# Kernel tuning notes

Hardware: AMD Instinct MI355X
Metric: run time of the kernel (lower is better)

The kernel has to match this reference:

```python
import math
import jax, jax.numpy as jnp
from jax import lax

D_MODEL = 2048
BATCH = 4
SEQ = 2048
DEPTH = 2
DEC_BATCH = 128
DEC_SEQ = 8

MIX_WIDTH = D_MODEL
M_WIDTH = MIX_WIDTH // 2
M_HEADS = 4
M_DK = M_WIDTH // M_HEADS
M_DV = M_WIDTH // M_HEADS
S_WIDTH = MIX_WIDTH - M_WIDTH
S_HEADDIM = 64
S_HEADS = S_WIDTH // S_HEADDIM
S_GROUPS = 2
S_STATE = 128
S_CONV = 4
S_CONV_DIM = S_WIDTH + 2 * S_GROUPS * S_STATE
D_FF = ((8 * D_MODEL) // 3 + 127) // 128 * 128
FFN_CONV = 3
CHUNK = 64
ALPHA = (2 * DEPTH) ** 0.25
BETA = (8 * DEPTH) ** -0.25
LN_EPS = 1e-5
GN_EPS = 1e-6
SPLIT_SIZES = (M_WIDTH, M_WIDTH, M_WIDTH, M_WIDTH, M_HEADS, M_HEADS, S_WIDTH, S_CONV_DIM, S_HEADS)
IN_DIM = M_WIDTH * 4 + M_HEADS * 2 + S_WIDTH + S_CONV_DIM + S_HEADS


def split_columns(u, sizes):
    idx = []
    acc = 0
    for s in sizes[:-1]:
        acc += s
        idx.append(acc)
    return jnp.split(u, idx, axis=-1)


def layer_norm(x, g, b):
    xf = x.astype(jnp.float32)
    mu = jnp.mean(xf, axis=-1, keepdims=True)
    var = jnp.mean(jnp.square(xf - mu), axis=-1, keepdims=True)
    return ((xf - mu) * lax.rsqrt(var + LN_EPS) * g + b).astype(x.dtype)


def causal_dwconv(xp, w, bias):
    K = w.shape[0]
    T = xp.shape[1] - K + 1
    out = xp[:, 0:T] * w[0]
    for j in range(1, K):
        out = out + xp[:, j:j + T] * w[j]
    return out + bias


def chunk_len(T):
    return CHUNK if T % CHUNK == 0 else T


def to_chunks(a, L):
    B, T = a.shape[0], a.shape[1]
    return jnp.moveaxis(a.reshape((B, T // L, L) + a.shape[2:]), 1, 0)


def from_chunks(a):
    nc, B, L = a.shape[0], a.shape[1], a.shape[2]
    return jnp.moveaxis(a, 0, 1).reshape((B, nc * L) + a.shape[3:])


def mlstm_chunk(carry, inp):
    C, n, m = carry
    q, k, v, ig, lf = inp
    L = q.shape[1]
    causal = jnp.tril(jnp.ones((L, L), dtype=bool))[None, :, :, None]
    b = jnp.cumsum(lf, axis=1)
    log_w = jnp.where(causal, b[:, :, None, :] - b[:, None, :, :] + ig[:, None, :, :], -jnp.inf)
    log_inter = b + m[:, None, :]
    m_t = jnp.maximum(log_inter, jnp.max(log_w, axis=2))
    w_intra = jnp.exp(log_w - m_t[:, :, None, :])
    w_inter = jnp.exp(log_inter - m_t)
    s = jnp.einsum('bthd,bshd->btsh', q, k) * w_intra
    num = jnp.einsum('btsh,bshe->bthe', s, v) + w_inter[..., None] * jnp.einsum('bthd,bhde->bthe', q, C)
    den = jnp.sum(s, axis=2) + w_inter * jnp.einsum('bthd,bhd->bth', q, n)
    h = num / jnp.maximum(jnp.abs(den), jnp.exp(-m_t))[..., None]
    m_end = m_t[:, -1]
    w_end = jnp.exp(b[:, -1:, :] - b + ig - m_end[:, None, :])
    decay = jnp.exp(b[:, -1] + m - m_end)
    C_new = decay[..., None, None] * C + jnp.einsum('bsh,bshd,bshe->bhde', w_end, k, v)
    n_new = decay[..., None] * n + jnp.einsum('bsh,bshd->bhd', w_end, k)
    return (C_new, n_new, m_end), h


def mlstm_mixer(q, k, v, o_pre, i_pre, f_pre, b_i, b_f, norm_w, C0, n0, m0):
    f32 = jnp.float32
    B, T = q.shape[0], q.shape[1]
    q = q.reshape(B, T, M_HEADS, M_DK).astype(f32)
    k = k.reshape(B, T, M_HEADS, M_DK).astype(f32) * (M_DK ** -0.5)
    v = v.reshape(B, T, M_HEADS, M_DV).astype(f32)
    ig = (i_pre + b_i).astype(f32)
    lf = jax.nn.log_sigmoid((f_pre + b_f).astype(f32))
    L = chunk_len(T)
    xs = (to_chunks(q, L), to_chunks(k, L), to_chunks(v, L), to_chunks(ig, L), to_chunks(lf, L))
    (C, n, m), h = lax.scan(mlstm_chunk, (C0.astype(f32), n0.astype(f32), m0.astype(f32)), xs)
    h = from_chunks(h)
    mu = jnp.mean(h, axis=-1, keepdims=True)
    var = jnp.mean(jnp.square(h - mu), axis=-1, keepdims=True)
    hn = ((h - mu) * lax.rsqrt(var + GN_EPS)).reshape(B, T, M_WIDTH) * norm_w.astype(f32)
    out = hn * jax.nn.sigmoid(o_pre.astype(f32))
    return out, C, n, m


def ssd_chunk(S, inp):
    xs, dt, a, Bm, Cm = inp
    L = xs.shape[1]
    causal = jnp.tril(jnp.ones((L, L), dtype=bool))[None, :, :, None, None]
    b = jnp.cumsum(a, axis=1)
    decay = jnp.exp(jnp.where(causal, b[:, :, None] - b[:, None], -jnp.inf))
    cb = jnp.einsum('btgn,bsgn->btsg', Cm, Bm)
    mw = cb[..., None] * decay * dt[:, None]
    y = jnp.einsum('btsgh,bsghp->btghp', mw, xs) + jnp.exp(b)[..., None] * jnp.einsum('btgn,bghpn->btghp', Cm, S)
    w_end = jnp.exp(b[:, -1:] - b) * dt
    S_new = jnp.exp(b[:, -1])[..., None, None] * S + jnp.einsum('bsgh,bsgn,bsghp->bghpn', w_end, Bm, xs)
    return S_new, y


def ssd_mixer(z, xbc, dt_pre, conv_w, conv_b, dt_bias, A_log, D_skip, norm_w, S0, conv0):
    f32 = jnp.float32
    B, T = z.shape[0], z.shape[1]
    HG = S_HEADS // S_GROUPS
    xp = jnp.concatenate([conv0.astype(xbc.dtype), xbc], axis=1)
    conv_new = xp[:, -(S_CONV - 1):]
    xbc = jax.nn.silu(causal_dwconv(xp, conv_w, conv_b)).astype(f32)
    xs, Bm, Cm = jnp.split(xbc, [S_WIDTH, S_WIDTH + S_GROUPS * S_STATE], axis=-1)
    xs = xs.reshape(B, T, S_GROUPS, HG, S_HEADDIM)
    Bm = Bm.reshape(B, T, S_GROUPS, S_STATE)
    Cm = Cm.reshape(B, T, S_GROUPS, S_STATE)
    dt = jax.nn.softplus(dt_pre.astype(f32) + dt_bias.astype(f32)).reshape(B, T, S_GROUPS, HG)
    A = -jnp.exp(A_log.astype(f32)).reshape(S_GROUPS, HG)
    a = dt * A
    L = chunk_len(T)
    S0 = S0.astype(f32).reshape(B, S_GROUPS, HG, S_HEADDIM, S_STATE)
    inp = (to_chunks(xs, L), to_chunks(dt, L), to_chunks(a, L), to_chunks(Bm, L), to_chunks(Cm, L))
    S, y = lax.scan(ssd_chunk, S0, inp)
    y = from_chunks(y) + D_skip.astype(f32).reshape(S_GROUPS, HG)[..., None] * xs
    g = (y.reshape(B, T, S_WIDTH) * jax.nn.silu(z.astype(f32))).reshape(B, T, S_GROUPS, S_WIDTH // S_GROUPS)
    g = g * lax.rsqrt(jnp.mean(jnp.square(g), axis=-1, keepdims=True) + GN_EPS)
    out = g.reshape(B, T, S_WIDTH) * norm_w.astype(f32)
    return out, S.reshape(B, S_HEADS, S_HEADDIM, S_STATE), conv_new


def conv_ffn(x, w_up, conv_w, conv_b, w_down, buf):
    up = x @ w_up
    xp = jnp.concatenate([buf.astype(up.dtype), up], axis=1)
    buf_new = xp[:, -(FFN_CONV - 1):]
    c = causal_dwconv(xp, conv_w, conv_b)
    g, val = jnp.split(c, 2, axis=-1)
    return (jax.nn.silu(g) * val) @ w_down, buf_new


def layer(x, st, p):
    C0, n0, m0, S0, sconv0, fconv0 = st
    (w_in, b_i, b_f, m_norm_w, s_conv_w, s_conv_b, dt_bias, A_log, D_skip, s_norm_w, w_out,
     ln1_g, ln1_b, w_up, f_conv_w, f_conv_b, w_down, ln2_g, ln2_b) = p
    u = x @ w_in
    q, k, v, o_pre, i_pre, f_pre, z, xbc, dt_pre = split_columns(u, SPLIT_SIZES)
    h_m, C, n, m = mlstm_mixer(q, k, v, o_pre, i_pre, f_pre, b_i, b_f, m_norm_w, C0, n0, m0)
    h_s, S, sconv = ssd_mixer(z, xbc, dt_pre, s_conv_w, s_conv_b, dt_bias, A_log, D_skip, s_norm_w, S0, sconv0)
    mix = jnp.concatenate([h_m, h_s], axis=-1).astype(x.dtype) @ w_out
    x = layer_norm(ALPHA * x + mix, ln1_g, ln1_b)
    f, fconv = conv_ffn(x, w_up, f_conv_w, f_conv_b, w_down, fconv0)
    x = layer_norm(ALPHA * x + f, ln2_g, ln2_b)
    return x, (C, n, m, S, sconv, fconv)


def trunk(x, states, params):
    new = [[] for _ in states]
    for l in range(DEPTH):
        st_l = tuple(s[l] for s in states)
        p_l = tuple(w[l] for w in params)
        x, ns = layer(x, st_l, p_l)
        for j in range(len(ns)):
            new[j].append(ns[j])
    return x, tuple(jnp.stack(a, axis=0) for a in new)


def setup_inputs(seed: int = 0) -> dict:
    key = jax.random.key(seed)
    ks = iter(jax.random.split(key, 40))
    f32 = jnp.float32

    def nrm(shape, scale):
        return scale * jax.random.normal(next(ks), shape, f32)

    x_prompt = nrm((BATCH, SEQ, D_MODEL), 1.0)
    x_sample = nrm((DEC_BATCH, DEC_SEQ, D_MODEL), 1.0)
    state_mlstm_C = nrm((DEPTH, DEC_BATCH, M_HEADS, M_DK, M_DV), 0.5)
    state_mlstm_n = nrm((DEPTH, DEC_BATCH, M_HEADS, M_DK), 0.5)
    state_mlstm_m = nrm((DEPTH, DEC_BATCH, M_HEADS), 1.0)
    state_ssm = nrm((DEPTH, DEC_BATCH, S_HEADS, S_HEADDIM, S_STATE), 0.5)
    state_ssm_conv = nrm((DEPTH, DEC_BATCH, S_CONV - 1, S_CONV_DIM), 1.0)
    state_ffn_conv = nrm((DEPTH, DEC_BATCH, FFN_CONV - 1, 2 * D_FF), 1.0)
    w_in = nrm((DEPTH, D_MODEL, IN_DIM), D_MODEL ** -0.5)
    mlstm_b_i = nrm((DEPTH, M_HEADS), 0.1)
    mlstm_b_f = jnp.linspace(3.0, 6.0, M_HEADS, dtype=f32)[None, :] + nrm((DEPTH, M_HEADS), 0.1)
    mlstm_norm_w = 1.0 + nrm((DEPTH, M_WIDTH), 0.02)
    ssm_conv_w = nrm((DEPTH, S_CONV, S_CONV_DIM), S_CONV ** -0.5)
    ssm_conv_b = nrm((DEPTH, S_CONV_DIM), 0.02)
    dt0 = jnp.exp(jax.random.uniform(next(ks), (DEPTH, S_HEADS), f32, math.log(1e-3), math.log(1e-1)))
    ssm_dt_bias = dt0 + jnp.log(-jnp.expm1(-dt0))
    ssm_A_log = jnp.log(jax.random.uniform(next(ks), (DEPTH, S_HEADS), f32, 1.0, 16.0))
    ssm_D = 1.0 + nrm((DEPTH, S_HEADS), 0.1)
    ssm_norm_w = 1.0 + nrm((DEPTH, S_WIDTH), 0.02)
    w_out = nrm((DEPTH, MIX_WIDTH, D_MODEL), BETA * MIX_WIDTH ** -0.5)
    ln1_g = 1.0 + nrm((DEPTH, D_MODEL), 0.02)
    ln1_b = nrm((DEPTH, D_MODEL), 0.02)
    ffn_w_up = nrm((DEPTH, D_MODEL, 2 * D_FF), D_MODEL ** -0.5)
    ffn_conv_w = nrm((DEPTH, FFN_CONV, 2 * D_FF), FFN_CONV ** -0.5)
    ffn_conv_b = nrm((DEPTH, 2 * D_FF), 0.02)
    ffn_w_down = nrm((DEPTH, D_FF, D_MODEL), BETA * D_FF ** -0.5)
    ln2_g = 1.0 + nrm((DEPTH, D_MODEL), 0.02)
    ln2_b = nrm((DEPTH, D_MODEL), 0.02)
    return {'x_prompt': x_prompt, 'x_sample': x_sample,
            'state_mlstm_C': state_mlstm_C, 'state_mlstm_n': state_mlstm_n, 'state_mlstm_m': state_mlstm_m,
            'state_ssm': state_ssm, 'state_ssm_conv': state_ssm_conv, 'state_ffn_conv': state_ffn_conv,
            'w_in': w_in, 'mlstm_b_i': mlstm_b_i, 'mlstm_b_f': mlstm_b_f, 'mlstm_norm_w': mlstm_norm_w,
            'ssm_conv_w': ssm_conv_w, 'ssm_conv_b': ssm_conv_b, 'ssm_dt_bias': ssm_dt_bias,
# ... rest of the reference not shown
```

## Files before the change

kernel.hip:

```cpp
#include <hip/hip_runtime.h>
#include <hip/hip_cooperative_groups.h>
#include <cstdio>
namespace cg = cooperative_groups;

#ifndef MK_MULTI
#define MK_MULTI 0
#endif
#ifndef PROBE_REP
#define PROBE_REP -99
#endif
#ifndef PROBE_SYNCS
#define PROBE_SYNCS 0
#endif

#define DEV __device__ __forceinline__
#define LAS __attribute__((address_space(3)))
typedef unsigned short bf16_t;
typedef short bf16x8 __attribute__((ext_vector_type(8)));
typedef float f32x4 __attribute__((ext_vector_type(4)));
typedef float f32x2 __attribute__((ext_vector_type(2)));
typedef unsigned u32x4 __attribute__((ext_vector_type(4)));
typedef unsigned u32x2 __attribute__((ext_vector_type(2)));

constexpr int D = 2048, NPR = 8192, NSM = 1024, NTOK = 9216, INP = 6912, IN_DIM = 6680, DFF = 5504, DFF2 = 11008;
// ... 258 lines not shown
#undef PG8_BAR
#undef PG8_SCHED
}
}

DEV int win_srccol(int n) { return n < 4096 ? n : (n < 6656 ? n + 8 : (n < 6664 ? n - 2560 : (n < 6680 ? n : -1))); }
DEV void transpose_tile(const float* __restrict__ src, int srcN, bf16_t* __restrict__ dst, int K, int n0, int k0, int mode, float* tile) {
    int tid_ = threadIdx.x; asm volatile("" : "+v"(tid_)); const int tid = tid_;
    f32x4 v[4];
#pragma unroll
    for (int i = 0; i < 4; ++i) {
        const int kk = (tid >> 5) + 16 * i, nn4 = (tid & 31) * 4, n = n0 + nn4;
        const int sc = mode ? win_srccol(n) : n;
        v[i] = (f32x4){0.f, 0.f, 0.f, 0.f};
        if (sc >= 0) v[i] = __builtin_nontemporal_load((const f32x4*)(src + (size_t)(k0 + kk) * srcN + sc));
        if (mode && n >= 1024 && n < 2048) v[i] = v[i] * 0.0625f;
    }
#pragma unroll
    for (int i = 0; i < 4; ++i) {
        const int kk = (tid >> 5) + 16 * i, nn4 = (tid & 31) * 4;
        tile[kk * 129 + nn4 + 0] = v[i][0]; tile[kk * 129 + nn4 + 1] = v[i][1]; tile[kk * 129 + nn4 + 2] = v[i][2]; tile[kk * 129 + nn4 + 3] = v[i][3];
    }
    __syncthreads();
#pragma unroll
    for (int i = 0; i < 2; ++i) {
        const int ch = tid + 512 * i, nn = ch >> 3, kk8 = (ch & 7) * 8;
        u32x4 w;
        w.x = pk2(tile[(kk8 + 0) * 129 + nn], tile[(kk8 + 1) * 129 + nn]); w.y = pk2(tile[(kk8 + 2) * 129 + nn], tile[(kk8 + 3) * 129 + nn]);
        w.z = pk2(tile[(kk8 + 4) * 129 + nn], tile[(kk8 + 5) * 129 + nn]); w.w = pk2(tile[(kk8 + 6) * 129 + nn], tile[(kk8 + 7) * 129 + nn]);
        *(u32x4*)(dst + (size_t)(n0 + nn) * K + k0 + kk8) = w;
    }
    __syncthreads();
}
DEV void phase_prologue(const P& p, unsigned char* lds) {
    float* tile = (float*)lds;
    constexpr int T_WIN = (INP / 128) * (D / 64), T_WOUT = (D / 128) * (D / 64), T_WUP = (DFF2 / 128) * (D / 64), T_WDN = (D / 128) * (DFF / 64);
    constexpr int T_L = T_WIN + T_WOUT + T_WUP + T_WDN, T_X = NTOK * D / 4096;
    const int total = 2 * T_L + T_X;
    for (int u = blockIdx.x; u < total; u += gridDim.x) {
        if (u < 2 * T_L) {
            const int l = u / T_L; int r = u % T_L;
            if (r < T_WIN) { const int nt = r / (D / 64), kt = r % (D / 64);
                transpose_tile(p.w_in + (size_t)l * D * IN_DIM, IN_DIM, (bf16_t*)(p.ws + WS_WIN) + (size_t)l * INP * D, D, nt * 128, kt * 64, 1, tile); }
            else if ((r -= T_WIN) < T_WOUT) { const int nt = r / (D / 64), kt = r % (D / 64);
                transpose_tile(p.w_out + (size_t)l * D * D, D, (bf16_t*)(p.ws + WS_WOUT) + (size_t)l * D * D, D, nt * 128, kt * 64, 0, tile); }
            else if ((r -= T_WOUT) < T_WUP) { const int nt = r / (D / 64), kt = r % (D / 64);
                transpose_tile(p.w_up + (size_t)l * D * DFF2, DFF2, (bf16_t*)(p.ws + WS_WUP) + (size_t)l * DFF2 * D, D, nt * 128, kt * 64, 0, tile); }
            else { r -= T_WUP; const int nt = r / (DFF / 64), kt = r % (DFF / 64);
                transpose_tile(p.w_down + (size_t)l * DFF * D, D, (bf16_t*)(p.ws + WS_WDN) + (size_t)l * D * DFF, DFF, nt * 128, kt * 64, 0, tile); }
        } else {
            const size_t e = (size_t)(u - 2 * T_L) * 4096 + threadIdx.x * 8;
            const float* s = e < (size_t)NPR * D ? p.x_prompt + e : p.x_sample + (e - (size_t)NPR * D);
            const f32x4 a = *(const f32x4*)s, b = *(const f32x4*)(s + 4);
            u32x4 w; w.x = pk2(a[0], a[1]); w.y = pk2(a[2], a[3]); w.z = pk2(b[0], b[1]); w.w = pk2(b[2], b[3]);
            *(u32x4*)((bf16_t*)(p.ws + WS_XB) + e) = w;
        }
    }
}

DEV void mlstm_local(const P& p, int l, int unit, unsigned char* lds) {
    const int bh = unit >> 5, c = unit & 31, b = bh >> 2, h = bh & 3;
    int tid_ = threadIdx.x; asm volatile("" : "+v"(tid_)); const int tid = tid_, lane = tid & 63, w = tid >> 6, fr = lane & 15, fq = lane >> 4;
    const bf16_t* U = (const bf16_t*)(p.ws + WS_U) + (size_t)(b * 2048 + c * 64) * INP;
    float* wsh = (float*)lds;
    bf16_t* KW = (bf16_t*)(lds + 1024);
    bf16_t* V = KW + 64 * 272;
    float* gstat = (float*)(p.ws + WS_GSTAT);
    if (w == 0) {
        const float ig = bf2f(U[(size_t)lane * INP + UIG + h]) + p.b_i[l * 4 + h];
        const float lf = logsigf_(bf2f(U[(size_t)lane * INP + UFG + h]) + p.b_f[l * 4 + h]);
        const float bs = wave_incl_sum(lf, lane);
        const float a = ig - bs;
        const float amax = wave_max(a);
        const float bsum = __shfl(bs, 63);
        wsh[lane] = expf(a - amax);
        if (lane == 0) { gstat[(bh * 32 + c) * 2] = bsum; gstat[(bh * 32 + c) * 2 + 1] = bsum + amax; }
    }
    __syncthreads();
#pragma unroll
    for (int i = 0; i < 4; ++i) {
        const int it = tid + 512 * i, s_ = it >> 5, d8 = (it & 31) * 8;
        const uint4 kv = *(const uint4*)(U + (size_t)s_ * INP + UK + h * 256 + d8);
        const uint4 vv = *(const uint4*)(U + (size_t)s_ * INP + UV + h * 256 + d8);
        const float ws_ = wsh[s_];
// ... 60 lines not shown
        for (int j = 0; j < 8; ++j) {
            const int c = cb + j;
            const float a = fA[c], bq = fB[c];
            float xf[8]; unpack8(xx[j], xf);
#pragma unroll
            for (int i = 0; i < 8; ++i) run[i] = a * run[i] + bq * xf[i];
            u32x4 wv; wv.x = pk2(run[0], run[1]); wv.y = pk2(run[2], run[3]); wv.z = pk2(run[4], run[5]); wv.w = pk2(run[6], run[7]);
            *(u32x4*)(Cp + (size_t)c * 65536) = wv;
        }
    }
    {
        float* o = p.out + O_PC + (size_t)(l * 16 + bh) * 65536;
        const int e = (int)(e0 >> 8), d0 = (int)(e0 & 255);
#pragma unroll
        for (int i = 0; i < 8; ++i) o[(d0 + i) * 256 + e] = run[i];
    }
    if (slab == 0 && tid < 256) {
        float r = 0.f;
        const float* nl = (const float*)(p.ws + WS_NLOC) + (size_t)bh * 32 * 256 + tid;
        float* ns = (float*)(p.ws + WS_NST) + (size_t)bh * 32 * 256 + tid;
        for (int c = 0; c < 32; ++c) { r = fA[c] * r + fB[c] * nl[c * 256]; ns[c * 256] = r; }
        p.out[O_PN + (size_t)(l * 16 + bh) * 256 + tid] = r;
    }
    __syncthreads();
}

DEV void ssd_scan(const P& p, int l, int unit, unsigned char* lds) {
    int tid_ = threadIdx.x; asm volatile("" : "+v"(tid_)); const int bhd = unit >> 2, slab = unit & 3, tid = tid_;
    float* dec = (float*)lds;
    if (tid < 32) dec[tid] = expf(((const float*)(p.ws + WS_SBSUM))[bhd * 32 + tid]);
    __syncthreads();
    const size_t e0 = (size_t)slab * 2048 + tid * 4;
    f32x4 run = (f32x4){0.f, 0.f, 0.f, 0.f};
    const float* Sp = (const float*)(p.ws + WS_SBUF) + (size_t)bhd * 32 * 8192 + e0;
    bf16_t* Tp = (bf16_t*)(p.ws + WS_ST) + (size_t)bhd * 32 * 8192 + e0;
#pragma unroll 1
    for (int cb = 0; cb < 32; cb += 8) {
        f32x4 xx[8];
#pragma unroll
        for (int j = 0; j < 8; ++j) xx[j] = __builtin_nontemporal_load((const f32x4*)(Sp + (size_t)(cb + j) * 8192));
#pragma unroll
        for (int j = 0; j < 8; ++j) {
            run = run * dec[cb + j] + xx[j];
            u32x2 wv; wv.x = pk2(run[0], run[1]); wv.y = pk2(run[2], run[3]);
            *(u32x2*)(Tp + (size_t)(cb + j) * 8192) = wv;
        }
    }
    *(f32x4*)(p.out + O_PS + (size_t)(l * 64 + bhd) * 8192 + e0) = run;
    __syncthreads();
}

DEV void convstate_copy(const P& p, int l, int unit) {
    const bf16_t* Ub = (const bf16_t*)(p.ws + WS_U);
    int tid_ = threadIdx.x; asm volatile("" : "+v"(tid_));
    for (int i = tid_; i < 3 * 1536; i += NTHR) {
        const int j = i / 1536, ch = i % 1536;
        if (unit < 4) p.out[O_PSC + ((size_t)(l * 4 + unit) * 3 + j) * 1536 + ch] = bf2f(Ub[(size_t)(unit * 2048 + 2045 + j) * INP + UXS + ch]);
        else { const int b = unit - 4; p.out[O_SSC + ((size_t)(l * 128 + b) * 3 + j) * 1536 + ch] = bf2f(Ub[(size_t)(NPR + b * 8 + 5 + j) * INP + UXS + ch]); }
    }
}

DEV void mlstm_out(const P& p, int l, int unit, unsigned char* lds) {
    const int bh = unit >> 5, c = unit & 31, b = bh >> 2, h = bh & 3;
    int tid_ = threadIdx.x; asm volatile("" : "+v"(tid_)); const int tid = tid_, lane = tid & 63, w = tid >> 6, fr = lane & 15, fq = lane >> 4;
    const int r0 = b * 2048 + c * 64;
    const bf16_t* U = (const bf16_t*)(p.ws + WS_U) + (size_t)r0 * INP;
    bf16_t* Qs = (bf16_t*)lds;
    bf16_t* Ks = Qs + 64 * 264;
    bf16_t* V = Ks + 64 * 264;
    bf16_t* Ss = V + 64 * 272;
    float* fl = (float*)(lds + 113664);
    float* bsh = fl; float* ash = fl + 64; float* mth = fl + 128; float* wint = fl + 192; float* rdn = fl + 256; float* qn = fl + 320; float* nprev = fl + 384; float* red = fl + 640;
    float* stat = fl + 1152;
    if (w == 0) {
        const float ig = bf2f(U[(size_t)lane * INP + UIG + h]) + p.b_i[l * 4 + h];
        const float lf = logsigf_(bf2f(U[(size_t)lane * INP + UFG + h]) + p.b_f[l * 4 + h]);
// ... 165 lines not shown
    }
    __syncthreads();
    const float* cw = p.s_conv_w + (size_t)l * 4 * 1536; const float* cb = p.s_conv_b + (size_t)l * 1536;
    bf16_t* XBC = (bf16_t*)(p.ws + WS_XBC) + (size_t)r0 * 1536;
    for (int i = 0; i < 12; ++i) {
        const int it = tid + 512 * i, t = it / 96, gidx = it % 96;
        const int ch8 = gidx < 64 ? g * 512 + gidx * 8 : (gidx < 80 ? 1024 + g * 128 + (gidx - 64) * 8 : 1280 + g * 128 + (gidx - 80) * 8);
        float v[8];
        ssd_conv8(U + (size_t)t * INP, c * 64 + t, cw, cb, ch8, v);
        { u32x4 wr_; wr_.x = pk2(v[0], v[1]); wr_.y = pk2(v[2], v[3]); wr_.z = pk2(v[4], v[5]); wr_.w = pk2(v[6], v[7]); *(u32x4*)(XBC + (size_t)t * 1536 + ch8) = wr_; }
        if (gidx >= 80) continue;
        if (gidx < 64) { const float sc = wsh[(gidx >> 3) * 64 + t];
            u32x4 wv; wv.x = pk2(v[0] * sc, v[1] * sc); wv.y = pk2(v[2] * sc, v[3] * sc); wv.z = pk2(v[4] * sc, v[5] * sc); wv.w = pk2(v[6] * sc, v[7] * sc);
            *(u32x4*)(XW + t * 528 + gidx * 8) = wv; }
        else { u32x4 wv; wv.x = pk2(v[0], v[1]); wv.y = pk2(v[2], v[3]); wv.z = pk2(v[4], v[5]); wv.w = pk2(v[6], v[7]);
            *(u32x4*)(Bmn + t * 144 + (gidx - 64) * 8) = wv; }
    }
    __syncthreads();
    f32x4 acc[4][8];
#pragma unroll
    for (int m = 0; m < 4; ++m)
#pragma unroll
        for (int n = 0; n < 8; ++n) acc[m][n] = (f32x4){0.f, 0.f, 0.f, 0.f};
#pragma unroll
    for (int ks = 0; ks < 2; ++ks) {
        bf16x8 xf[4];
#pragma unroll
        for (int m = 0; m < 4; ++m) xf[m] = tr_frag(XW, 528, 32 * ks, 64 * w + 16 * m, lane);
#pragma unroll
        for (int n = 0; n < 8; ++n) { const bf16x8 bf_ = tr_frag(Bmn, 144, 32 * ks, 16 * n, lane);
#pragma unroll
            for (int m = 0; m < 4; ++m) acc[m][n] = mfma16(bf_, xf[m], acc[m][n]); }
    }
    float* Sp = (float*)(p.ws + WS_SBUF) + (size_t)((b * 16 + g * 8 + w) * 32 + c) * 8192;
#pragma unroll
    for (int m = 0; m < 4; ++m)
#pragma unroll
        for (int n = 0; n < 8; ++n) *(f32x4*)(Sp + (16 * m + fr) * 128 + 16 * n + fq * 4) = acc[m][n];
    __syncthreads();
}

DEV void ssd_out(const P& p, int l, int unit, unsigned char* lds) {
    const int b = unit >> 6, g = (unit >> 5) & 1, c = unit & 31;
    int tid_ = threadIdx.x; asm volatile("" : "+v"(tid_)); const int tid = tid_, lane = tid & 63, w = tid >> 6, fr = lane & 15, fq = lane >> 4;
    const int r0 = b * 2048 + c * 64;
    const bf16_t* U = (const bf16_t*)(p.ws + WS_U) + (size_t)r0 * INP;
    bf16_t* Xs = (bf16_t*)lds;
    bf16_t* Bm = Xs + 64 * 528;
    bf16_t* Cm = Bm + 64 * 136;
    float* CB = (float*)(lds + 102400);
    float* bsh = (float*)(lds + 119808);
    float* dtsh = bsh + 512;
    float* red = dtsh + 512;
    float* stat = red + 512;
    const int head = g * 8 + w;
    {
        const float dt = softplusf_(bf2f(U[(size_t)lane * INP + UDT + head]) + p.dt_bias[l * 16 + head]);
        const float a = -expf(p.A_log[l * 16 + head]) * dt;
        const float bs = wave_incl_sum(a, lane);
        bsh[w * 64 + lane] = bs; dtsh[w * 64 + lane] = dt;
    }
    const bf16_t* XBC = (const bf16_t*)(p.ws + WS_XBC) + (size_t)r0 * 1536;
#pragma unroll
    for (int i = 0; i < 12; ++i) {
        const int it = tid + 512 * i, t = it / 96, gidx = it % 96;
        const int ch8 = gidx < 64 ? g * 512 + gidx * 8 : (gidx < 80 ? 1024 + g * 128 + (gidx - 64) * 8 : 1280 + g * 128 + (gidx - 80) * 8);
        const u32x4 wv = *(const u32x4*)(XBC + (size_t)t * 1536 + ch8);
        if (gidx < 64) *(u32x4*)(Xs + t * 528 + gidx * 8) = wv;
        else if (gidx < 80) *(u32x4*)(Bm + t * 136 + (gidx - 64) * 8) = wv;
        else *(u32x4*)(Cm + t * 136 + (gidx - 80) * 8) = wv;
    }
// ... 123 lines not shown
#pragma unroll
    for (int i = 0; i < 4; ++i) {
        const int idx = tid + 512 * i, t = idx >> 8, d = idx & 255;
        const float q = bf2f(U[(size_t)t * INP + UQ + h * 256 + d]), k = bf2f(U[(size_t)t * INP + UK + h * 256 + d]), v = bf2f(U[(size_t)t * INP + UV + h * 256 + d]);
        qn[t * 256 + d] = q; kn[t * 256 + d] = k; vn[t * 256 + d] = v; qT[d * 8 + t] = q; kwT[d * 8 + t] = k * sc[16 + t];
    }
    __syncthreads();
    {
        const int t = w;
        const f32x4 qv = *(const f32x4*)(qn + t * 256 + lane * 4);
        float dot[9];
#pragma unroll
        for (int s = 0; s < 8; ++s) { const f32x4 kv = *(const f32x4*)(kn + s * 256 + lane * 4); dot[s] = qv[0] * kv[0] + qv[1] * kv[1] + qv[2] * kv[2] + qv[3] * kv[3]; }
        { const f32x4 nv = *(const f32x4*)(n0 + lane * 4); dot[8] = qv[0] * nv[0] + qv[1] * nv[1] + qv[2] * nv[2] + qv[3] * nv[3]; }
#pragma unroll
        for (int s = 0; s < 9; ++s) dot[s] = wave_sum(dot[s]);
        float den = 0.f;
#pragma unroll
        for (int s = 0; s < 8; ++s) { const float sv = (s <= t) ? dot[s] * expf(sc[48 + t] - sc[32 + t] + sc[40 + s]) : 0.f; den += sv; if (lane == 0) sc[64 + t * 8 + s] = sv; }
        den += sc[t] * dot[8];
        if (lane == 0) sc[8 + t] = 1.0f / fmaxf(fabsf(den), expf(-sc[32 + t]));
    }
    if (tid < 256) {
        float a = sc[24] * n0[tid];
#pragma unroll
        for (int s = 0; s < 8; ++s) a += kwT[tid * 8 + s];
        p.out[O_SN + sidx * 256 + tid] = a;
    }
    const int e4 = lane * 4;
    f32x4 num[8], vv[8];
#pragma unroll
    for (int t = 0; t < 8; ++t) { num[t] = (f32x4){0.f, 0.f, 0.f, 0.f}; vv[t] = *(const f32x4*)(vn + t * 256 + e4); }
    const float decay = sc[24];
#pragma unroll 1
    for (int ib = 0; ib < 4; ++ib) {
        f32x4 cc[8];
#pragma unroll
        for (int j = 0; j < 8; ++j) cc[j] = __builtin_nontemporal_load((const f32x4*)(C0 + (size_t)(w + 8 * (ib * 8 + j)) * 256 + e4));
#pragma unroll
        for (int j = 0; j < 8; ++j) {
            const int d = w + 8 * (ib * 8 + j);
            const f32x4 q0 = *(const f32x4*)(qT + d * 8), q1 = *(const f32x4*)(qT + d * 8 + 4), k0 = *(const f32x4*)(kwT + d * 8), k1 = *(const f32x4*)(kwT + d * 8 + 4);
            f32x4 cn = cc[j] * decay;
#pragma unroll
            for (int t = 0; t < 4; ++t) { num[t] += cc[j] * q0[t]; num[4 + t] += cc[j] * q1[t]; cn += vv[t] * k0[t]; cn += vv[4 + t] * k1[t]; }
            __builtin_nontemporal_store(cn, (f32x4*)(Cout + (size_t)d * 256 + e4));
        }
    }
#pragma unroll
    for (int t = 0; t < 8; ++t) *(f32x4*)(red + (w * 8 + t) * 256 + e4) = num[t];
    __syncthreads();
    {
        const int t = w;
        f32x4 hv = (f32x4){0.f, 0.f, 0.f, 0.f};
#pragma unroll
        for (int ww = 0; ww < 8; ++ww) hv += *(const f32x4*)(red + (ww * 8 + t) * 256 + e4);
        hv = hv * sc[t];
#pragma unroll
        for (int s = 0; s < 8; ++s) hv += vv[s] * sc[64 + t * 8 + s];
        hv = hv * sc[8 + t];
        const float mu = wave_sum(hv[0] + hv[1] + hv[2] + hv[3]) * (1.0f / 256.0f);
        const f32x4 dv = hv - mu;
        const float var = wave_sum(dv[0] * dv[0] + dv[1] * dv[1] + dv[2] * dv[2] + dv[3] * dv[3]) * (1.0f / 256.0f);
        const float rs = rsqrtf(var + 1e-6f);
        const uint2 ov = *(const uint2*)(U + (size_t)t * INP + UO + h * 256 + e4);
        const f32x4 nw = *(const f32x4*)(p.m_norm_w + l * 1024 + h * 256 + e4);
        const float o0 = dv[0] * rs * nw[0] * sigmoidf_(bflo(ov.x)), o1 = dv[1] * rs * nw[1] * sigmoidf_(bfhi(ov.x));
        const float o2 = dv[2] * rs * nw[2] * sigmoidf_(bflo(ov.y)), o3 = dv[3] * rs * nw[3] * sigmoidf_(bfhi(ov.y));
        u32x2 wv; wv.x = pk2(o0, o1); wv.y = pk2(o2, o3);
        *(u32x2*)((bf16_t*)(p.ws + WS_MIXIN) + (size_t)(r0 + t) * D + h * 256 + e4) = wv;
    }
    __syncthreads();
}

DEV void smp_ssd(const P& p, int l, int unit, unsigned char* lds) {
    const int b = unit >> 1, g = unit & 1;
    int tid_ = threadIdx.x; asm volatile("" : "+v"(tid_)); const int tid = tid_, lane = tid & 63, w = tid >> 6, fr = lane & 15, fq = lane >> 4;
    const int r0 = NPR + b * 8;
    const bf16_t* U = (const bf16_t*)(p.ws + WS_U) + (size_t)r0 * INP;
// ... 37 lines not shown
                o[4] += w1[0] * xf[4]; o[5] += w1[1] * xf[5]; o[6] += w1[2] * xf[6]; o[7] += w1[3] * xf[7];
            }
#pragma unroll
            for (int k = 0; k < 8; ++k) o[k] = siluf_(o[k]);
            if (gidx < 64) {
#pragma unroll
                for (int k = 0; k < 8; ++k) xs[t * 512 + gidx * 8 + k] = o[k]; }
            else if (gidx < 80) {
#pragma unroll
                for (int k = 0; k < 8; ++k) Bmf[t * 128 + (gidx - 64) * 8 + k] = o[k]; }
            else { u32x4 wv; wv.x = pk2(o[0], o[1]); wv.y = pk2(o[2], o[3]); wv.z = pk2(o[4], o[5]); wv.w = pk2(o[6], o[7]); *(u32x4*)(Cmb + t * 136 + (gidx - 80) * 8) = wv; }
        }
    }
    __syncthreads();
#pragma unroll
    for (int i = 0; i < 8; ++i) {
        const int idx = tid + 512 * i, hp = idx >> 3, s = idx & 7, hd = hp >> 6;
        xwT[hp * 8 + s] = xs[s * 512 + hp] * expf(bLs[hd] - bsh[hd * 8 + s]) * dtsh[hd * 8 + s];
    }
    if (tid < 64) {
        const int t = tid >> 3, s = tid & 7; float a = 0.f;
        for (int n = 0; n < 128; ++n) a += bf2f(Cmb[t * 136 + n]) * Bmf[s * 128 + n];
        CBs[t * 8 + s] = a;
    }
    __syncthreads();
    { const int hd = tid >> 6, t = (tid >> 3) & 7, s = tid & 7;
      MW[tid] = (s <= t) ? CBs[t * 8 + s] * expf(bsh[hd * 8 + t] - bsh[hd * 8 + s]) * dtsh[hd * 8 + s] : 0.f; }
    __syncthreads();
    const int head = g * 8 + w;
    const size_t sidx = (size_t)(l * 128 + b) * 16 + head;
    const float* S0 = p.st_ssm + sidx * 8192; float* So = p.out + O_SS + sidx * 8192;
    const float dA = expf(bLs[w]);
    f32x4 acc[4];
#pragma unroll
    for (int nt = 0; nt < 4; ++nt) {
        acc[nt] = (f32x4){0.f, 0.f, 0.f, 0.f};
        const int pp = 16 * nt + fr;
        const f32x4 xw0 = *(const f32x4*)(xwT + (64 * w + pp) * 8), xw1 = *(const f32x4*)(xwT + (64 * w + pp) * 8 + 4);
        f32x4 sv[4][2];
#pragma unroll
        for (int ks = 0; ks < 4; ++ks) { sv[ks][0] = __builtin_nontemporal_load((const f32x4*)(S0 + pp * 128 + 32 * ks + fq * 8)); sv[ks][1] = __builtin_nontemporal_load((const f32x4*)(S0 + pp * 128 + 32 * ks + fq * 8 + 4)); }
#pragma unroll
        for (int ks = 0; ks < 4; ++ks) {
            const int n0 = 32 * ks + fq * 8;
            const f32x4 s0 = sv[ks][0], s1 = sv[ks][1];
            union { u32x4 u; bf16x8 v; } bfr;
            bfr.u.x = pk2(s0[0], s0[1]); bfr.u.y = pk2(s0[2], s0[3]); bfr.u.z = pk2(s1[0], s1[1]); bfr.u.w = pk2(s1[2], s1[3]);
            const bf16x8 af = *(const bf16x8*)(Cmb + fr * 136 + n0);
            acc[nt] = mfma16(af, bfr.v, acc[nt]);
            f32x4 o0 = s0 * dA, o1 = s1 * dA;
#pragma unroll
            for (int s = 0; s < 8; ++s) {
                const float xv = s < 4 ? xw0[s & 3] : xw1[s & 3];
                const f32x4 bm0 = *(const f32x4*)(Bmf + s * 128 + n0), bm1 = *(const f32x4*)(Bmf + s * 128 + n0 + 4);
                o0 += bm0 * xv; o1 += bm1 * xv;
            }
            __builtin_nontemporal_store(o0, (f32x4*)(So + pp * 128 + n0)); __builtin_nontemporal_store(o1, (f32x4*)(So + pp * 128 + n0 + 4));
        }
        asm volatile("" ::: "memory");
    }
    const float dsk = p.D_skip[l * 16 + head];
    float gts[4][4];
#pragma unroll
    for (int j = 0; j < 4; ++j) {
        const int t = (fq & 1) * 4 + j;
        const float eb = expf(bsh[w * 8 + t]);
        float ssq = 0.f;
#pragma unroll
        for (int nt = 0; nt < 4; ++nt) {
            const int hp = 64 * w + 16 * nt + fr;
            float y = eb * acc[nt][j] + dsk * xs[t * 512 + hp];
#pragma unroll
            for (int s = 0; s < 8; ++s) y += MW[(w * 8 + t) * 8 + s] * xs[s * 512 + hp];
            const float z = bf2f(U[(size_t)t * INP + UZ + g * 512 + hp]);
// ... 186 lines not shown
        pg8::EpiBf16 E{(bf16_t*)(p.ws + WS_U), INP, nullptr};
        pg8::gemm_phase<pg8::EpiBf16, pg8::StaticOrder>((LAS unsigned char*)lds, g, S, E);
    } else if (q == 1) {
        const int par = bid & 1;
#pragma unroll 1
        for (int half = 0; half < 2; ++half) {
            if ((half ^ par) == 0) {
                for (int u = bid; u < 512; u += G) smp_mlstm(p, l, u, lds);
                for (int u = bid; u < 256; u += G) smp_ssd(p, l, u, lds);
            } else {
                for (int u = bid; u < 512; u += G) mlstm_local(p, l, u, lds);
                for (int u = bid; u < 256; u += G) ssd_local(p, l, u, lds);
            }
        }
    } else if (q == 2) {
        for (int u = bid; u < 256; u += G) mlstm_scan(p, l, u, lds);
        for (int u = bid; u < 256; u += G) ssd_scan(p, l, u, lds);
        for (int u = bid; u < 132; u += G) convstate_copy(p, l, u);
    } else if (q == 3) {
        for (int u = bid; u < 512; u += G) mlstm_out(p, l, u, lds);
        for (int u = bid; u < 256; u += G) ssd_out(p, l, u, lds);
    } else if (q == 4) {
        pg8::Gemm g{(const bf16_t*)(p.ws + WS_MIXIN), (const bf16_t*)(p.ws + WS_WOUT) + (size_t)l * D * D, NTOK, D, D};
        pg8::EpiBf16 E{(bf16_t*)(p.ws + WS_MIXF), D, (float*)(p.ws + WS_PART)};
        if (G == 256) { pg8::TailSplitOrder S; S.init(D, bid); pg8::gemm_phase<pg8::EpiBf16, pg8::TailSplitOrder>((LAS unsigned char*)lds, g, S, E); }
        else { pg8::StaticOrder S; S.init(NTOK, D, D, G, bid); pg8::gemm_phase<pg8::EpiBf16, pg8::StaticOrder>((LAS unsigned char*)lds, g, S, E); }
    } else if (q == 5) {
        phase_ln(p, l, 0);
    } else if (q == 6) {
        pg8::Gemm g{(const bf16_t*)(p.ws + WS_XB), (const bf16_t*)(p.ws + WS_WUP) + (size_t)l * DFF2 * D, NTOK, DFF2, D};
        pg8::StaticOrder S; S.init(NTOK, DFF2, D, G, bid);
        pg8::EpiBf16 E{(bf16_t*)(p.ws + WS_UP), DFF2, nullptr};
        pg8::gemm_phase<pg8::EpiBf16, pg8::StaticOrder>((LAS unsigned char*)lds, g, S, E);
    } else if (q == 7) {
        phase_ffn_gate(p, l);
    } else if (q == 8) {
        pg8::Gemm g{(const bf16_t*)(p.ws + WS_ACT), (const bf16_t*)(p.ws + WS_WDN) + (size_t)l * D * DFF, NTOK, D, DFF};
        pg8::EpiBf16 E{(bf16_t*)(p.ws + WS_MIXF), D, (float*)(p.ws + WS_PART)};
        if (G == 256) { pg8::TailSplitOrder S; S.init(DFF, bid); pg8::gemm_phase<pg8::EpiBf16, pg8::TailSplitOrder>((LAS unsigned char*)lds, g, S, E); }
        else { pg8::StaticOrder S; S.init(NTOK, D, DFF, G, bid); pg8::gemm_phase<pg8::EpiBf16, pg8::StaticOrder>((LAS unsigned char*)lds, g, S, E); }
    } else {
        phase_ln(p, l, 1);
    }
}
#if MK_MULTI
template <int T> __global__ void __launch_bounds__(NTHR, 2) k_unit(P p) {
    extern __shared__ __attribute__((aligned(16))) unsigned char lds[];
    const int l = p.ph_lo; int bid = blockIdx.x, G = gridDim.x;
    if (T == 11) for (int u = bid; u < 512; u += G) smp_mlstm(p, l, u, lds);
    if (T == 12) for (int u = bid; u < 256; u += G) smp_ssd(p, l, u, lds);
    if (T == 13) for (int u = bid; u < 512; u += G) mlstm_local(p, l, u, lds);
    if (T == 14) for (int u = bid; u < 256; u += G) ssd_local(p, l, u, lds);
    if (T == 31) for (int u = bid; u < 512; u += G) mlstm_out(p, l, u, lds);
    if (T == 32) for (int u = bid; u < 256; u += G) ssd_out(p, l, u, lds);
    if (T == 21) for (int u = bid; u < 256; u += G) mlstm_scan(p, l, u, lds);
    if (T == 22) for (int u = bid; u < 256; u += G) ssd_scan(p, l, u, lds);
}
template <int Q> __global__ void __launch_bounds__(NTHR, 2) k_phase(P p) {
    extern __shared__ __attribute__((aligned(16))) unsigned char lds[];
    if (Q < 0) phase_prologue(p, lds); else run_phase(p, p.ph_lo, Q, lds);
}
#else
__global__ void __launch_bounds__(NTHR, 2) mk_fwd(P p) {
    extern __shared__ __attribute__((aligned(16))) unsigned char lds[];
    cg::grid_group grid = cg::this_grid();
    if (p.ph_hi < 0) grid.sync();
    if (threadIdx.x < 4) ((unsigned*)(lds + LDS_BYTES - 16))[threadIdx.x] = 0u;
    __syncthreads();
    (void)xcd_barrier_post((unsigned*)(p.ws + WS_BAR), (volatile LAS unsigned*)(lds + LDS_BYTES - 16));
#define GSYNC() do { XcdBarrier b_; b_.bar = (unsigned*)(p.ws + WS_BAR); b_.x = xb_xcc_id(); b_.st = (volatile LAS unsigned*)(lds + LDS_BYTES - 16); xcd_barrier(b_); } while (0)
    phase_prologue(p, lds);
#pragma unroll 1
    for (int l = 0; l < 2; ++l) {
        GSYNC(); run_phase(p, l, 0, lds);
        GSYNC(); run_phase(p, l, 1, lds);
        GSYNC(); run_phase(p, l, 2, lds);
        GSYNC(); run_phase(p, l, 3, lds);
        GSYNC(); run_phase(p, l, 4, lds);
        GSYNC(); run_phase(p, l, 5, lds);
        GSYNC(); run_phase(p, l, 6, lds);
        GSYNC(); run_phase(p, l, 7, lds);
        GSYNC(); run_phase(p, l, 8, lds);
        GSYNC(); run_phase(p, l, 9, lds);
    }
    for (int i = 0; i < PROBE_SYNCS; ++i) GSYNC();
}
#endif

extern "C" void kernel_launch(void* const* d_in, const int* in_sizes, int n_in, void* d_out, int out_size, void* d_ws, size_t ws_size, hipStream_t stream) {
    static int grid = 0;
    if (grid == 0) {
        if (n_in != 27 || ws_size < WS_END) { fprintf(stderr, "kernel_launch: unexpected n_in %d or ws_size %zu (need %zu)\n", n_in, ws_size, (size_t)WS_END); grid = -1; return; }
        int dev = 0, cus = 0, per_cu = 0;
        hipGetDevice(&dev);
        hipDeviceGetAttribute(&cus, hipDeviceAttributeMultiprocessorCount, dev);
#if MK_MULTI
        const void* fns[11] = {(const void*)k_phase<-1>, (const void*)k_phase<0>, (const void*)k_phase<1>, (const void*)k_phase<2>, (const void*)k_phase<3>, (const void*)k_phase<4>, (const void*)k_phase<5>,
                               (const void*)k_phase<6>, (const void*)k_phase<7>, (const void*)k_phase<8>, (const void*)k_phase<9>};
        for (int i = 0; i < 11; ++i) if (hipFuncSetAttribute(fns[i], hipFuncAttributeMaxDynamicSharedMemorySize, LDS_BYTES) != hipSuccess) { fprintf(stderr, "kernel_launch: hipFuncSetAttribute failed\n"); grid = -1; return; }
#else
        if (hipFuncSetAttribute((const void*)mk_fwd, hipFuncAttributeMaxDynamicSharedMemorySize, LDS_BYTES) != hipSuccess) { fprintf(stderr, "kernel_launch: hipFuncSetAttribute failed\n"); grid = -1; return; }
        hipOccupancyMaxActiveBlocksPerMultiprocessor(&per_cu, (const void*)mk_fwd, NTHR, LDS_BYTES);
        (void)hipGetLastError();
#endif
// ... 38 lines not shown
```

Before: 3.040 ms.

## Defer layer-1 weight transposes, store SSD chunk states in bf16, prefetch state loads

With a 256-block grid, the prologue now transposes only layer-0 weights. Layer-1 weight transposes move into the tail of the layer-0 up-projection GEMM phase, run by blocks 12 and above, so they fill slack instead of delaying the start. The SSD per-chunk state buffer is written and read as bf16 instead of fp32, halving that intermediate traffic at some precision cost in the scan. The decode-step mLSTM C-state and SSM state loads are software-pipelined, loading the next batch while computing the current one. The register prefetch adds register pressure.

```diff
diff --git a/kernel.hip b/kernel.hip
--- a/kernel.hip
+++ b/kernel.hip
@@ -314,14 +314,14 @@
     }
     __syncthreads();
 }
-DEV void phase_prologue(const P& p, unsigned char* lds) {
+DEV void phase_prologue(const P& p, unsigned char* lds, int l_lo, int l_hi, bool with_x, int b0, int nb) {
     float* tile = (float*)lds;
     constexpr int T_WIN = (INP / 128) * (D / 64), T_WOUT = (D / 128) * (D / 64), T_WUP = (DFF2 / 128) * (D / 64), T_WDN = (D / 128) * (DFF / 64);
     constexpr int T_L = T_WIN + T_WOUT + T_WUP + T_WDN, T_X = NTOK * D / 4096;
-    const int total = 2 * T_L + T_X;
-    for (int u = blockIdx.x; u < total; u += gridDim.x) {
-        if (u < 2 * T_L) {
-            const int l = u / T_L; int r = u % T_L;
+    const int nw = (l_hi - l_lo) * T_L, total = nw + (with_x ? T_X : 0);
+    for (int u = b0; u < total; u += nb) {
+        if (u < nw) {
+            const int l = l_lo + u / T_L; int r = u % T_L;
             if (r < T_WIN) { const int nt = r / (D / 64), kt = r % (D / 64);
                 transpose_tile(p.w_in + (size_t)l * D * IN_DIM, IN_DIM, (bf16_t*)(p.ws + WS_WIN) + (size_t)l * INP * D, D, nt * 128, kt * 64, 1, tile); }
             else if ((r -= T_WIN) < T_WOUT) { const int nt = r / (D / 64), kt = r % (D / 64);
@@ -331,7 +331,7 @@
             else { r -= T_WUP; const int nt = r / (DFF / 64), kt = r % (DFF / 64);
                 transpose_tile(p.w_down + (size_t)l * DFF * D, D, (bf16_t*)(p.ws + WS_WDN) + (size_t)l * D * DFF, DFF, nt * 128, kt * 64, 0, tile); }
         } else {
-            const size_t e = (size_t)(u - 2 * T_L) * 4096 + threadIdx.x * 8;
+            const size_t e = (size_t)(u - nw) * 4096 + threadIdx.x * 8;
             const float* s = e < (size_t)NPR * D ? p.x_prompt + e : p.x_sample + (e - (size_t)NPR * D);
             const f32x4 a = *(const f32x4*)s, b = *(const f32x4*)(s + 4);
             u32x4 w; w.x = pk2(a[0], a[1]); w.y = pk2(a[2], a[3]); w.z = pk2(b[0], b[1]); w.w = pk2(b[2], b[3]);
@@ -458,16 +458,16 @@
     __syncthreads();
     const size_t e0 = (size_t)slab * 2048 + tid * 4;
     f32x4 run = (f32x4){0.f, 0.f, 0.f, 0.f};
-    const float* Sp = (const float*)(p.ws + WS_SBUF) + (size_t)bhd * 32 * 8192 + e0;
+    const bf16_t* Sp = (const bf16_t*)(p.ws + WS_SBUF) + (size_t)bhd * 32 * 8192 + e0;
     bf16_t* Tp = (bf16_t*)(p.ws + WS_ST) + (size_t)bhd * 32 * 8192 + e0;
 #pragma unroll 1
     for (int cb = 0; cb < 32; cb += 8) {
-        f32x4 xx[8];
-#pragma unroll
-        for (int j = 0; j < 8; ++j) xx[j] = __builtin_nontemporal_load((const f32x4*)(Sp + (size_t)(cb + j) * 8192));
+        uint2 xx[8];
+#pragma unroll
+        for (int j = 0; j < 8; ++j) xx[j] = *(const uint2*)(Sp + (size_t)(cb + j) * 8192);
 #pragma unroll
         for (int j = 0; j < 8; ++j) {
-            run = run * dec[cb + j] + xx[j];
+            run = run * dec[cb + j] + (f32x4){bflo(xx[j].x), bfhi(xx[j].x), bflo(xx[j].y), bfhi(xx[j].y)};
             u32x2 wv; wv.x = pk2(run[0], run[1]); wv.y = pk2(run[2], run[3]);
             *(u32x2*)(Tp + (size_t)(cb + j) * 8192) = wv;
         }
@@ -699,11 +699,11 @@
 #pragma unroll
             for (int m = 0; m < 4; ++m) acc[m][n] = mfma16(bf_, xf[m], acc[m][n]); }
     }
-    float* Sp = (float*)(p.ws + WS_SBUF) + (size_t)((b * 16 + g * 8 + w) * 32 + c) * 8192;
+    bf16_t* Sp = (bf16_t*)(p.ws + WS_SBUF) + (size_t)((b * 16 + g * 8 + w) * 32 + c) * 8192;
 #pragma unroll
     for (int m = 0; m < 4; ++m)
 #pragma unroll
-        for (int n = 0; n < 8; ++n) *(f32x4*)(Sp + (16 * m + fr) * 128 + 16 * n + fq * 4) = acc[m][n];
+        for (int n = 0; n < 8; ++n) { u32x2 wv; wv.x = pk2(acc[m][n][0], acc[m][n][1]); wv.y = pk2(acc[m][n][2], acc[m][n][3]); *(u32x2*)(Sp + (16 * m + fr) * 128 + 16 * n + fq * 4) = wv; }
     __syncthreads();
 }
 
@@ -893,19 +893,28 @@
 #pragma unroll
     for (int t = 0; t < 8; ++t) { num[t] = (f32x4){0.f, 0.f, 0.f, 0.f}; vv[t] = *(const f32x4*)(vn + t * 256 + e4); }
     const float decay = sc[24];
+    {
+        f32x4 cn_[8];
+#pragma unroll
+        for (int j = 0; j < 8; ++j) cn_[j] = __builtin_nontemporal_load((const f32x4*)(C0 + (size_t)(w + 8 * j) * 256 + e4));
 #pragma unroll 1
-    for (int ib = 0; ib < 4; ++ib) {
-        f32x4 cc[8];
-#pragma unroll
-        for (int j = 0; j < 8; ++j) cc[j] = __builtin_nontemporal_load((const f32x4*)(C0 + (size_t)(w + 8 * (ib * 8 + j)) * 256 + e4));
-#pragma unroll
-        for (int j = 0; j < 8; ++j) {
-            const int d = w + 8 * (ib * 8 + j);
-            const f32x4 q0 = *(const f32x4*)(qT + d * 8), q1 = *(const f32x4*)(qT + d * 8 + 4), k0 = *(const f32x4*)(kwT + d * 8), k1 = *(const f32x4*)(kwT + d * 8 + 4);
-            f32x4 cn = cc[j] * decay;
-#pragma unroll
-            for (int t = 0; t < 4; ++t) { num[t] += cc[j] * q0[t]; num[4 + t] += cc[j] * q1[t]; cn += vv[t] * k0[t]; cn += vv[4 + t] * k1[t]; }
-            __builtin_nontemporal_store(cn, (f32x4*)(Cout + (size_t)d * 256 + e4));
+        for (int ib = 0; ib < 4; ++ib) {
+            f32x4 cc[8];
+#pragma unroll
+            for (int j = 0; j < 8; ++j) cc[j] = cn_[j];
+            if (ib < 3) {
+#pragma unroll
+                for (int j = 0; j < 8; ++j) cn_[j] = __builtin_nontemporal_load((const f32x4*)(C0 + (size_t)(w + 8 * ((ib + 1) * 8 + j)) * 256 + e4));
+            }
+#pragma unroll
+            for (int j = 0; j < 8; ++j) {
+                const int d = w + 8 * (ib * 8 + j);
+                const f32x4 q0 = *(const f32x4*)(qT + d * 8), q1 = *(const f32x4*)(qT + d * 8 + 4), k0 = *(const f32x4*)(kwT + d * 8), k1 = *(const f32x4*)(kwT + d * 8 + 4);
+                f32x4 cn = cc[j] * decay;
+#pragma unroll
+                for (int t = 0; t < 4; ++t) { num[t] += cc[j] * q0[t]; num[4 + t] += cc[j] * q1[t]; cn += vv[t] * k0[t]; cn += vv[4 + t] * k1[t]; }
+                __builtin_nontemporal_store(cn, (f32x4*)(Cout + (size_t)d * 256 + e4));
+            }
         }
     }
 #pragma unroll
@@ -1009,6 +1018,9 @@
     const float* S0 = p.st_ssm + sidx * 8192; float* So = p.out + O_SS + sidx * 8192;
     const float dA = expf(bLs[w]);
     f32x4 acc[4];
+    f32x4 svn[4][2];
+#pragma unroll
+    for (int ks = 0; ks < 4; ++ks) { svn[ks][0] = __builtin_nontemporal_load((const f32x4*)(S0 + fr * 128 + 32 * ks + fq * 8)); svn[ks][1] = __builtin_nontemporal_load((const f32x4*)(S0 + fr * 128 + 32 * ks + fq * 8 + 4)); }
 #pragma unroll
     for (int nt = 0; nt < 4; ++nt) {
         acc[nt] = (f32x4){0.f, 0.f, 0.f, 0.f};
@@ -1016,7 +1028,11 @@
         const f32x4 xw0 = *(const f32x4*)(xwT + (64 * w + pp) * 8), xw1 = *(const f32x4*)(xwT + (64 * w + pp) * 8 + 4);
         f32x4 sv[4][2];
 #pragma unroll
-        for (int ks = 0; ks < 4; ++ks) { sv[ks][0] = __builtin_nontemporal_load((const f32x4*)(S0 + pp * 128 + 32 * ks + fq * 8)); sv[ks][1] = __builtin_nontemporal_load((const f32x4*)(S0 + pp * 128 + 32 * ks + fq * 8 + 4)); }
+        for (int ks = 0; ks < 4; ++ks) { sv[ks][0] = svn[ks][0]; sv[ks][1] = svn[ks][1]; }
+        if (nt < 3) {
+#pragma unroll
+            for (int ks = 0; ks < 4; ++ks) { svn[ks][0] = __builtin_nontemporal_load((const f32x4*)(S0 + (pp + 16) * 128 + 32 * ks + fq * 8)); svn[ks][1] = __builtin_nontemporal_load((const f32x4*)(S0 + (pp + 16) * 128 + 32 * ks + fq * 8 + 4)); }
+        }
 #pragma unroll
         for (int ks = 0; ks < 4; ++ks) {
             const int n0 = 32 * ks + fq * 8;
@@ -1269,6 +1285,7 @@
         pg8::StaticOrder S; S.init(NTOK, DFF2, D, G, bid);
         pg8::EpiBf16 E{(bf16_t*)(p.ws + WS_UP), DFF2, nullptr};
         pg8::gemm_phase<pg8::EpiBf16, pg8::StaticOrder>((LAS unsigned char*)lds, g, S, E);
+        if (l == 0 && G == 256 && bid >= 12) phase_prologue(p, lds, 1, 2, false, bid - 12, 244);
     } else if (q == 7) {
         phase_ffn_gate(p, l);
     } else if (q == 8) {
@@ -1295,7 +1312,7 @@
 }
 template <int Q> __global__ void __launch_bounds__(NTHR, 2) k_phase(P p) {
     extern __shared__ __attribute__((aligned(16))) unsigned char lds[];
-    if (Q < 0) phase_prologue(p, lds); else run_phase(p, p.ph_lo, Q, lds);
+    if (Q < 0) phase_prologue(p, lds, 0, gridDim.x == 256 ? 1 : 2, true, blockIdx.x, gridDim.x); else run_phase(p, p.ph_lo, Q, lds);
 }
 #else
 __global__ void __launch_bounds__(NTHR, 2) mk_fwd(P p) {
@@ -1306,7 +1323,7 @@
     __syncthreads();
     (void)xcd_barrier_post((unsigned*)(p.ws + WS_BAR), (volatile LAS unsigned*)(lds + LDS_BYTES - 16));
 #define GSYNC() do { XcdBarrier b_; b_.bar = (unsigned*)(p.ws + WS_BAR); b_.x = xb_xcc_id(); b_.st = (volatile LAS unsigned*)(lds + LDS_BYTES - 16); xcd_barrier(b_); } while (0)
-    phase_prologue(p, lds);
+    phase_prologue(p, lds, 0, gridDim.x == 256 ? 1 : 2, true, blockIdx.x, gridDim.x);
 #pragma unroll 1
     for (int l = 0; l < 2; ++l) {
         GSYNC(); run_phase(p, l, 0, lds);
```

Measured after the change: 2.998 ms. About the same (-1.4%).
